# Performance work log

Hardware: AMD Instinct MI355X
Metric: run time of the kernel (lower is better)

Reference implementation:

```python
"""Hybrid streaming-encoder layer: parallel gated branches (Griffin-style merge).

Inputs:  x   (BATCH, SEQ, D_MODEL) float32 residual stream
         mem (BATCH, MEM_LEN, D_MODEL) float32 fixed memory tokens
         per-layer parameters stacked on a leading DEPTH axis.
Output:  (BATCH, SEQ, D_MODEL) float32.

Per layer: h = RMSNorm(x); one combined input projection of h feeds three
branches -- forgetting attention (FoX), an S5 complex-diagonal state-space layer
(+GLU) and a 4-head cross-attention into mem. Each branch output is multiplied
by a SiLU gate of its own width, projected to D_MODEL, the three projections
are merged with per-channel sigmoid gates computed from h, followed by one
output projection and a residual add. A final RMSNorm closes the trunk.
"""
import math
import jax, jax.numpy as jnp
from jax import lax
import numpy as np

D_MODEL = 1024
BATCH = 4
SEQ = 8192
DEPTH = 1

MEM_LEN = 256
EPS = 1e-6
NEG = -1e30

FOX_HEAD_DIM = 64
D_FOX = 3 * D_MODEL // 4
FOX_HEADS = D_FOX // FOX_HEAD_DIM
Q_BLOCK = 128

D_S5 = 3 * D_MODEL // 4
S5_GROUP = 16
S5_GROUPS = D_S5 // S5_GROUP
S5_STATE = 64

D_MEM = D_MODEL // 2
MEM_HEADS = 4
MEM_HEAD_DIM = D_MEM // MEM_HEADS

N_BRANCH = 3
IN_SIZES = (D_FOX, D_FOX, D_FOX, FOX_HEADS, D_FOX,
            D_S5, D_S5,
            D_MEM, D_MEM,
            N_BRANCH * D_MODEL)
N_IN = sum(IN_SIZES)


def rms_norm(x, g):
    xf = x.astype(jnp.float32)
    y = xf * lax.rsqrt(jnp.mean(xf * xf, axis=-1, keepdims=True) + EPS)
    return (y * g.astype(jnp.float32)).astype(x.dtype)


def split_cols(z):
    offs = np.cumsum(np.array(IN_SIZES))[:-1].tolist()
    return jnp.split(z, offs, axis=-1)


def forgetting_attention(q, k, v, log_f):
    """q,k,v: (B,L,H,Dh); log_f: (B,L,H) float32 log forget gates.
    logit[t,s] = q_t.k_s/sqrt(Dh) + F_t - F_s for s<=t, F = cumsum(log_f)."""
    Bn, L, H, Dh = q.shape
    nb = L // Q_BLOCK
    F = jnp.cumsum(log_f, axis=1).transpose(0, 2, 1)
    kh = k.astype(jnp.float32).transpose(0, 2, 1, 3)
    vh = v.astype(jnp.float32).transpose(0, 2, 1, 3)
    qb = (q.astype(jnp.float32) * (Dh ** -0.5)).reshape(Bn, nb, Q_BLOCK, H, Dh).transpose(1, 0, 3, 2, 4)
    Fq = F.reshape(Bn, H, nb, Q_BLOCK).transpose(2, 0, 1, 3)
    starts = jnp.arange(nb, dtype=jnp.int32) * Q_BLOCK
    key_pos = jnp.arange(L, dtype=jnp.int32)

    def block(args):
        qi, Fi, s0 = args
        s = jnp.einsum('bhqd,bhkd->bhqk', qi, kh)
        s = s + Fi[..., None] - F[:, :, None, :]
        qpos = s0 + jnp.arange(Q_BLOCK, dtype=jnp.int32)
        s = jnp.where(key_pos[None, :] <= qpos[:, None], s, NEG)
        p = jax.nn.softmax(s, axis=-1)
        return jnp.einsum('bhqk,bhkd->bhqd', p, vh)

    out = lax.map(block, (qb, Fq, starts))
    return out.transpose(1, 0, 3, 2, 4).reshape(Bn, L, H * Dh).astype(q.dtype)


def s5_ssm(u, lam_re, lam_im, log_step, b_re, b_im, c_re, c_im, d_skip):
    """u: (B,L,D_S5). Groups of S5_GROUP channels drive a complex diagonal state
    of size S5_STATE (MIMO). ZOH discretisation; y = Re(C h) + D*u."""
    Bn, L, _ = u.shape
    f32 = jnp.float32
    uf = u.astype(f32).reshape(Bn, L, S5_GROUPS, S5_GROUP)
    step = jnp.exp(log_step.astype(f32))[:, None]
    lr, li = lam_re.astype(f32), lam_im.astype(f32)
    mag = jnp.exp(lr * step)
    ab_re, ab_im = mag * jnp.cos(li * step), mag * jnp.sin(li * step)
    den = lr * lr + li * li
    nr, ni = ab_re - 1.0, ab_im
    f_re = (nr * lr + ni * li) / den
    f_im = (ni * lr - nr * li) / den
    br, bi = b_re.astype(f32), b_im.astype(f32)
    bb_re = f_re[..., None] * br - f_im[..., None] * bi
    bb_im = f_re[..., None] * bi + f_im[..., None] * br
    x_re = jnp.einsum('gph,blgh->blgp', bb_re, uf)
    x_im = jnp.einsum('gph,blgh->blgp', bb_im, uf)
    a_re = jnp.broadcast_to(ab_re[None, None], (1, L, S5_GROUPS, S5_STATE))
    a_im = jnp.broadcast_to(ab_im[None, None], (1, L, S5_GROUPS, S5_STATE))

    def combine(e1, e2):
        a1r, a1i, b1r, b1i = e1
        a2r, a2i, b2r, b2i = e2
        return (a2r * a1r - a2i * a1i,
                a2r * a1i + a2i * a1r,
                a2r * b1r - a2i * b1i + b2r,
                a2r * b1i + a2i * b1r + b2i)

    _, _, h_re, h_im = lax.associative_scan(combine, (a_re, a_im, x_re, x_im), axis=1)
    y = (jnp.einsum('ghp,blgp->blgh', c_re.astype(f32), h_re)
         - jnp.einsum('ghp,blgp->blgh', c_im.astype(f32), h_im))
    y = y + d_skip.astype(f32).reshape(S5_GROUPS, S5_GROUP) * uf
    return y.reshape(Bn, L, D_S5).astype(u.dtype)


def memory_attention(q, mk, mv):
    """q: (B,L,Hm,Dm); mk,mv: (B,M,Hm,Dm)."""
    Bn, L = q.shape[:2]
    s = jnp.einsum('blhd,bmhd->bhlm', q.astype(jnp.float32), mk.astype(jnp.float32)) * (MEM_HEAD_DIM ** -0.5)
    p = jax.nn.softmax(s, axis=-1)
    o = jnp.einsum('bhlm,bmhd->blhd', p, mv.astype(jnp.float32))
    return o.reshape(Bn, L, D_MEM).astype(q.dtype)


def setup_inputs(seed: int = 0) -> dict:
    key = jax.random.key(seed)
    ks = jax.random.split(key, 24)
    f32 = jnp.float32
    nrm = lambda k, shape, scale: jax.random.normal(k, shape, f32) * scale
    x = nrm(ks[0], (BATCH, SEQ, D_MODEL), 1.0)
    mem = nrm(ks[1], (BATCH, MEM_LEN, D_MODEL), 1.0)
    g_norm = 1.0 + nrm(ks[2], (DEPTH, D_MODEL), 0.02)
    g_mem_norm = 1.0 + nrm(ks[3], (DEPTH, D_MODEL), 0.02)
    g_final = 1.0 + nrm(ks[4], (D_MODEL,), 0.02)
    w_in = nrm(ks[5], (DEPTH, D_MODEL, N_IN), D_MODEL ** -0.5)
    b_forget = jax.random.uniform(ks[6], (DEPTH, FOX_HEADS), f32, 1.0, 4.0)
    b_merge = nrm(ks[7], (DEPTH, N_BRANCH * D_MODEL), 0.01)
    w_mem_kv = nrm(ks[8], (DEPTH, D_MODEL, 2 * D_MEM), D_MODEL ** -0.5)
    lam_re = -0.5 + nrm(ks[9], (DEPTH, S5_GROUPS, S5_STATE), 0.01)
    lam_im = (math.pi * jnp.arange(S5_STATE, dtype=f32))[None, None, :] + nrm(ks[10], (DEPTH, S5_GROUPS, S5_STATE), 0.01)
    log_step = jax.random.uniform(ks[11], (DEPTH, S5_GROUPS), f32, math.log(1e-3), math.log(1e-1))
    s5_b_re = nrm(ks[12], (DEPTH, S5_GROUPS, S5_STATE, S5_GROUP), (2 * S5_GROUP) ** -0.5)
    s5_b_im = nrm(ks[13], (DEPTH, S5_GROUPS, S5_STATE, S5_GROUP), (2 * S5_GROUP) ** -0.5)
    s5_c_re = nrm(ks[14], (DEPTH, S5_GROUPS, S5_GROUP, S5_STATE), (2 * S5_STATE) ** -0.5)
    s5_c_im = nrm(ks[15], (DEPTH, S5_GROUPS, S5_GROUP, S5_STATE), (2 * S5_STATE) ** -0.5)
    s5_d = nrm(ks[16], (DEPTH, D_S5), 1.0)
    w_glu = nrm(ks[17], (DEPTH, D_S5, D_S5), D_S5 ** -0.5)
    b_glu = nrm(ks[18], (DEPTH, D_S5), 0.01)
    w_proj_fox = nrm(ks[19], (DEPTH, D_FOX, D_MODEL), D_FOX ** -0.5)
    w_proj_s5 = nrm(ks[20], (DEPTH, D_S5, D_MODEL), D_S5 ** -0.5)
    w_proj_mem = nrm(ks[21], (DEPTH, D_MEM, D_MODEL), D_MEM ** -0.5)
    w_out = nrm(ks[22], (DEPTH, D_MODEL, D_MODEL), D_MODEL ** -0.5)
    return {"x": x, "mem": mem, "g_norm": g_norm, "g_mem_norm": g_mem_norm, "g_final": g_final,
            "w_in": w_in, "b_forget": b_forget, "b_merge": b_merge, "w_mem_kv": w_mem_kv,
            "lam_re": lam_re, "lam_im": lam_im, "log_step": log_step,
            "s5_b_re": s5_b_re, "s5_b_im": s5_b_im, "s5_c_re": s5_c_re, "s5_c_im": s5_c_im,
            "s5_d": s5_d, "w_glu": w_glu, "b_glu": b_glu,
            "w_proj_fox": w_proj_fox, "w_proj_s5": w_proj_s5, "w_proj_mem": w_proj_mem, "w_out": w_out}


def reference(x, mem, g_norm, g_mem_norm, g_final, w_in, b_forget, b_merge, w_mem_kv,
              lam_re, lam_im, log_step, s5_b_re, s5_b_im, s5_c_re, s5_c_im, s5_d,
              w_glu, b_glu, w_proj_fox, w_proj_s5, w_proj_mem, w_out):
    Bn, L, _ = x.shape
    M = mem.shape[1]
    for l in range(DEPTH):
        h = rms_norm(x, g_norm[l])
        z = h @ w_in[l]
        q, k, v, fl, gf, u, gs, qm, gm, gl = split_cols(z)

        log_f = jax.nn.log_sigmoid(fl.astype(jnp.float32) + b_forget[l].astype(jnp.float32))
        y_fox = forgetting_attention(q.reshape(Bn, L, FOX_HEADS, FOX_HEAD_DIM),
                                     k.reshape(Bn, L, FOX_HEADS, FOX_HEAD_DIM),
                                     v.reshape(Bn, L, FOX_HEADS, FOX_HEAD_DIM), log_f)
        y_fox = y_fox * jax.nn.silu(gf)

        y_s5 = s5_ssm(u, lam_re[l], lam_im[l], log_step[l], s5_b_re[l], s5_b_im[l],
                      s5_c_re[l], s5_c_im[l], s5_d[l])
        y_s5 = jax.nn.gelu(y_s5)
        y_s5 = y_s5 * jax.nn.sigmoid(y_s5 @ w_glu[l] + b_glu[l])
        y_s5 = y_s5 * jax.nn.silu(gs)

        kv = rms_norm(mem, g_mem_norm[l]) @ w_mem_kv[l]
        mk, mv = jnp.split(kv, 2, axis=-1)
        y_mem = memory_attention(qm.reshape(Bn, L, MEM_HEADS, MEM_HEAD_DIM),
                                 mk.reshape(Bn, M, MEM_HEADS, MEM_HEAD_DIM),
                                 mv.reshape(Bn, M, MEM_HEADS, MEM_HEAD_DIM))
        y_mem = y_mem * jax.nn.silu(gm)

        gates = jax.nn.sigmoid(gl + b_merge[l]).reshape(Bn, L, N_BRANCH, D_MODEL)
        merged = (gates[:, :, 0] * (y_fox @ w_proj_fox[l])
                  + gates[:, :, 1] * (y_s5 @ w_proj_s5[l])
                  + gates[:, :, 2] * (y_mem @ w_proj_mem[l]))
        x = x + merged @ w_out[l]
    return rms_norm(x, g_final)
```

## Files before the change

### kernel.hip

```cpp
#include <hip/hip_runtime.h>
#include <hip/hip_cooperative_groups.h>
#include <stdint.h>
#include <stdio.h>
namespace cg = cooperative_groups;

#ifndef COOP
#define COOP 1
#define XCD_MODE 0
#endif

#define DI __device__ __forceinline__
#ifdef ONLY_PHASE
#define PH(n) ((n) == ONLY_PHASE && p.phase_lo <= (n) && (n) <= p.phase_hi)
#else
#define PH(n) (p.phase_lo <= (n) && (n) <= p.phase_hi)
#endif
#define SYNC_BEFORE(n)                                        \
  if (p.phase_lo < (n) && (n) <= p.phase_hi) {                \
    xcd_barrier(xb);                                          \
  }
typedef unsigned short u16;
using bf16x8 = __attribute__((ext_vector_type(8))) short;
using f32x4 = __attribute__((ext_vector_type(4))) float;
using u32x4 = __attribute__((ext_vector_type(4))) unsigned;
// ... 68 lines not shown
  float e = __expf(2.f * z);
  float th = 1.f - 2.f / (e + 1.f);
  return 0.5f * x * (1.f + th);
}
DI float wave_sum(float v) {
#pragma unroll
  for (int o = 32; o > 0; o >>= 1) v += __shfl_xor(v, o);
  return v;
}
DI f32x4 mfma16(bf16x8 a, bf16x8 b, f32x4 c) { return __builtin_amdgcn_mfma_f32_16x16x32_bf16(a, b, c, 0, 0, 0); }

template <bool SWAP, int DEPTH = 1, bool LEAN = false, bool NEXTPF = false>
DI void gemm_core(f32x4 (&acc)[4][4], const u16* __restrict__ A, int lda, const u16* __restrict__ Bt, int ldb, int K, char* smem,
                  bool preloaded = false, const u16* An = nullptr, int ldan = 0, const u16* Btn = nullptr, int ldbn = 0) {
  const int tid = threadIdx.x, lane = tid & 63, w = tid >> 6, wr = w >> 1, wc = w & 1, l15 = lane & 15, g = lane >> 4;
  const int lrow = tid >> 3, lch = tid & 7;
  const char* ap = (const char*)A;
  const char* bp = (const char*)Bt;
  const unsigned aoff = (unsigned)(lrow * lda + lch * 8) * 2u;
  const unsigned boff = (unsigned)(lrow * ldb + lch * 8) * 2u;
  u32x4 ra0[4], rb0[4], ra1[4], rb1[4];
  const int nk = K >> 6;
#define G_LOAD(RA, RB, KT)                                                        \
  _Pragma("unroll") for (int c = 0; c < 4; ++c) {                                 \
    RA[c] = *(const u32x4*)(ap + ((size_t)c * 64 * lda + (KT) * 128) + aoff);     \
    RB[c] = *(const u32x4*)(bp + ((size_t)c * 64 * ldb + (KT) * 128) + boff);     \
  }
#define G_STORE(RA, RB, BO)                                                       \
  _Pragma("unroll") for (int c = 0; c < 4; ++c) {                                 \
    *(u32x4*)(wbase + (BO) + c * 32 * 128) = RA[c];                               \
    *(u32x4*)(wbase + (BO) + 16384 + c * 32 * 128) = RB[c];                       \
  }
#define G_COMPUTE_FULL(BO)                                                             \
  {                                                                               \
    bf16x8 af[2][4], bfr[2][4];                                                   \
    _Pragma("unroll") for (int i = 0; i < 4; ++i) af[0][i] = *(const bf16x8*)(ard0 + (BO) + i * 16 * 128);  \
    _Pragma("unroll") for (int j = 0; j < 4; ++j) bfr[0][j] = *(const bf16x8*)(brd0 + (BO) + j * 16 * 128); \
    _Pragma("unroll") for (int i = 0; i < 4; ++i) af[1][i] = *(const bf16x8*)(ard1 + (BO) + i * 16 * 128);  \
    _Pragma("unroll") for (int j = 0; j < 4; ++j) bfr[1][j] = *(const bf16x8*)(brd1 + (BO) + j * 16 * 128); \
    __builtin_amdgcn_sched_barrier(0);                                            \
    __builtin_amdgcn_s_setprio(1);                                                \
    _Pragma("unroll") for (int s = 0; s < 2; ++s)                                 \
      _Pragma("unroll") for (int i = 0; i < 4; ++i)                               \
        _Pragma("unroll") for (int j = 0; j < 4; ++j)                             \
          acc[i][j] = SWAP ? mfma16(bfr[s][j], af[s][i], acc[i][j]) : mfma16(af[s][i], bfr[s][j], acc[i][j]); \
    __builtin_amdgcn_s_setprio(0);                                                \
  }
#define G_COMPUTE_LEAN(BO)                                                        \
  _Pragma("unroll") for (int s = 0; s < 2; ++s) {                                 \
    bf16x8 af[4];                                                                 \
    _Pragma("unroll") for (int i = 0; i < 4; ++i) af[i] = *(const bf16x8*)((s ? ard1 : ard0) + (BO) + i * 16 * 128);  \
    _Pragma("unroll") for (int j = 0; j < 4; ++j) {                               \
      const bf16x8 bfr = *(const bf16x8*)((s ? brd1 : brd0) + (BO) + j * 16 * 128);   \
      _Pragma("unroll") for (int i = 0; i < 4; ++i)                               \
        acc[i][j] = SWAP ? mfma16(bfr, af[i], acc[i][j]) : mfma16(af[i], bfr, acc[i][j]); \
    }                                                                             \
  }
#define G_COMPUTE(BO) if constexpr (LEAN) { G_COMPUTE_LEAN(BO) } else { G_COMPUTE_FULL(BO) }
  char* wbase = smem + lrow * 128 + ((lch ^ ((lrow >> 1) & 7)) << 4);
  const int hsw = l15 >> 1;
  const char* ard0 = smem + (wr * 64 + l15) * 128 + ((g ^ hsw) << 4);
  const char* ard1 = smem + (wr * 64 + l15) * 128 + (((4 + g) ^ hsw) << 4);
  const char* brd0 = smem + 16384 + (wc * 64 + l15) * 128 + ((g ^ hsw) << 4);
  const char* brd1 = smem + 16384 + (wc * 64 + l15) * 128 + (((4 + g) ^ hsw) << 4);
  if constexpr (DEPTH == 2) {
    G_LOAD(ra0, rb0, 0);
    G_LOAD(ra1, rb1, 1);
    G_STORE(ra0, rb0, 0);
    __syncthreads();
    for (int kt = 0; kt < nk; kt += 2) {
      if (kt + 2 < nk) G_LOAD(ra0, rb0, kt + 2);
      __builtin_amdgcn_sched_barrier(0);
      G_COMPUTE(0);
      __builtin_amdgcn_sched_barrier(0);
      G_STORE(ra1, rb1, 32768);
      __syncthreads();
      if (kt + 3 < nk) G_LOAD(ra1, rb1, kt + 3);
      __builtin_amdgcn_sched_barrier(0);
      G_COMPUTE(32768);
      __builtin_amdgcn_sched_barrier(0);
      if (kt + 2 < nk) G_STORE(ra0, rb0, 0);
      __syncthreads();
    }
  } else if constexpr (LEAN) {
#define G_LOADH(P, OFF, LD, KT)                                                   \
  _Pragma("unroll") for (int c = 0; c < 4; ++c) ra0[c] = *(const u32x4*)((P) + ((size_t)c * 64 * (LD) + (KT) * 128) + (OFF));
#define G_STOREH(BO)                                                              \
  _Pragma("unroll") for (int c = 0; c < 4; ++c) *(u32x4*)(wbase + (BO) + c * 32 * 128) = ra0[c];
#define G_COMPUTE_S(BO, S)                                                        \
  {                                                                               \
    bf16x8 af[4];                                                                 \
    _Pragma("unroll") for (int i = 0; i < 4; ++i) af[i] = *(const bf16x8*)((S ? ard1 : ard0) + (BO) + i * 16 * 128);  \
    _Pragma("unroll") for (int j = 0; j < 4; ++j) {                               \
      const bf16x8 bfr = *(const bf16x8*)((S ? brd1 : brd0) + (BO) + j * 16 * 128);   \
      _Pragma("unroll") for (int i = 0; i < 4; ++i)                               \
        acc[i][j] = SWAP ? mfma16(bfr, af[i], acc[i][j]) : mfma16(af[i], bfr, acc[i][j]); \
    }                                                                             \
  }
#define G_HALF(CUR, NXT, KTN)                                                     \
  {                                                                               \
    const int ktn_ = (KTN) < nk ? (KTN) : nk - 1;                                 \
    G_LOADH(ap, aoff, lda, ktn_)                                                  \
    __builtin_amdgcn_sched_barrier(0);                                            \
    G_COMPUTE_S(CUR, 0)                                                           \
    __builtin_amdgcn_sched_barrier(0);                                            \
    G_STOREH(NXT)                                                                 \
    G_LOADH(bp, boff, ldb, ktn_)                                                  \
    __builtin_amdgcn_sched_barrier(0);                                            \
    G_COMPUTE_S(CUR, 1)                                                           \
    __builtin_amdgcn_sched_barrier(0);                                            \
    G_STOREH((NXT) + 16384)                                                       \
    __syncthreads();                                                              \
  }
    G_LOADH(ap, aoff, lda, 0)
    G_STOREH(0)
    G_LOADH(bp, boff, ldb, 0)
    G_STOREH(16384)
    __syncthreads();
    for (int kt = 0; kt < nk; kt += 2) {
      G_HALF(0, 32768, kt + 1)
      G_HALF(32768, 0, kt + 2)
    }
#undef G_LOADH
#undef G_STOREH
#undef G_COMPUTE_S
#undef G_HALF
  } else {
    const int grow = w * 8 + (lane >> 3);
    const int glc = (lane & 7) ^ ((w * 4 + (lane >> 4)) & 7);
    const unsigned gaoff = (unsigned)(grow * lda + glc * 8) * 2u;
    const unsigned gboff = (unsigned)(grow * ldb + glc * 8) * 2u;
    char* gl = smem + w * 1024 + lane * 16;
#define G_GLDS(KT, BO)                                                            \
  _Pragma("unroll") for (int c = 0; c < 4; ++c) {                                 \
    __builtin_amdgcn_global_load_lds((const unsigned*)(ap + ((size_t)c * 64 * lda + (size_t)(KT) * 128) + gaoff),          \
                                     (unsigned*)(gl + (BO) + c * 4096), 16, 0, 0);                                          \
    __builtin_amdgcn_global_load_lds((const unsigned*)(bp + ((size_t)c * 64 * ldb + (size_t)(KT) * 128) + gboff),          \
                                     (unsigned*)(gl + (BO) + 16384 + c * 4096), 16, 0, 0);                                  \
  }
    if (!(NEXTPF && preloaded)) {
      G_GLDS(0, 0)
      __syncthreads();
    }
    for (int kt = 0; kt < nk; kt += 2) {
      G_GLDS(kt + 1, 32768)
      __builtin_amdgcn_sched_barrier(0);
      G_COMPUTE(0);
      __syncthreads();
      if constexpr (!NEXTPF) {
        const int k2 = (kt + 2 < nk) ? kt + 2 : nk - 1;
        G_GLDS(k2, 0)
      } else if (kt + 2 < nk) {
        G_GLDS(kt + 2, 0)
      } else if (An) {
        const char* apn = (const char*)An;
        const char* bpn = (const char*)Btn;
        const unsigned gan = (unsigned)(grow * ldan + glc * 8) * 2u;
        const unsigned gbn = (unsigned)(grow * ldbn + glc * 8) * 2u;
#pragma unroll
        for (int c = 0; c < 4; ++c) {
          __builtin_amdgcn_global_load_lds((const unsigned*)(apn + ((size_t)c * 64 * ldan) + gan), (unsigned*)(gl + c * 4096), 16, 0, 0);
          __builtin_amdgcn_global_load_lds((const unsigned*)(bpn + ((size_t)c * 64 * ldbn) + gbn), (unsigned*)(gl + 16384 + c * 4096), 16, 0, 0);
        }
      }
      __builtin_amdgcn_sched_barrier(0);
      G_COMPUTE(32768);
      __syncthreads();
    }
#undef G_GLDS
  }
#undef G_LOAD
#undef G_STORE
#undef G_COMPUTE
#undef G_COMPUTE_FULL
#undef G_COMPUTE_LEAN
}

DI void zero_acc(f32x4 (&acc)[4][4]) {
#pragma unroll
  for (int i = 0; i < 4; ++i)
#pragma unroll
    for (int j = 0; j < 4; ++j) acc[i][j] = f32x4{0.f, 0.f, 0.f, 0.f};
}

DI void swz(int v, int NT, int GN, int& mt, int& nt) {
#if XCD_MODE == 0
  int xcd = v & 7, j = v >> 3;
#else
  int xcd = (v & 511) >> 6, j = ((v >> 9) << 6) + (v & 63);
#endif
  int per_mg = 8 * NT;
  int mg = j / per_mg, r = j - mg * per_mg;
  int ng = r / (8 * GN), wv = r - ng * (8 * GN);
  mt = xcd * 32 + mg * 8 + (wv & 7);
  nt = ng * GN + (wv >> 3);
}

DI void epi_rowmajor(const f32x4 (&acc)[4][4], u16* dst, int ld, int m0, int c0, int mode, char* smem) {
  const int tid = threadIdx.x, lane = tid & 63, w = tid >> 6, wr = w >> 1, wc = w & 1, l15 = lane & 15, g = lane >> 4;
#pragma unroll
  for (int i = 0; i < 4; ++i) {
    const int row = wr * 64 + i * 16 + l15;
#pragma unroll
    for (int j = 0; j < 4; ++j) {
      f32x4 v = acc[i][j];
      if (mode == 1) { v[0] *= QSCALE; v[1] *= QSCALE; v[2] *= QSCALE; v[3] *= QSCALE; }
      else if (mode == 2) { v[0] = siluf_(v[0]); v[1] = siluf_(v[1]); v[2] = siluf_(v[2]); v[3] = siluf_(v[3]); }
      u32x2 o = {pack2(v[0], v[1]), pack2(v[2], v[3])};
      *(u32x2*)(smem + row * 272 + (wc * 64 + j * 16 + g * 4) * 2) = o;
// ... 414 lines not shown
  const int nblk = gridDim.x, bid = blockIdx.x;
  char* ws = p.ws;
  XcdBarrier xb;
  xb.bar = (unsigned*)(ws + OFF_CTL + 4096); xb.x = 0; xb.st = (volatile unsigned*)(smem + 73712);
  if (p.phase_lo < p.phase_hi) {
    if (threadIdx.x < 2) xb.st[threadIdx.x] = 0u;
    __syncthreads();
    xb = xcd_barrier_post((unsigned*)(ws + OFF_CTL + 4096), (volatile unsigned*)(smem + 73712));
    grid.sync();
  }
  u16* hbuf = (u16*)(ws + OFF_H);
  u16* qbuf = (u16*)(ws + OFF_Q);
  u16* gfbuf = (u16*)(ws + OFF_GF);
  u16* ubuf = (u16*)(ws + OFF_U);
  u16* gsbuf = (u16*)(ws + OFF_GS);
  u16* ys5a = (u16*)(ws + OFF_YS5A);
  u16* qmbuf = (u16*)(ws + OFF_QM);
  u16* gmbuf = (u16*)(ws + OFF_GM);
  u16* merged = (u16*)(ws + OFF_MERGED);
  u16* WinT = (u16*)(ws + OFF_WINT);
  u16* WglT = (u16*)(ws + OFF_WGLT);
  u16* WkvT = (u16*)(ws + OFF_WKVT);
  u16* WoutT = (u16*)(ws + OFF_WOUTT);
  u16* WpfT = (u16*)(ws + OFF_WPFT);
  u16* WpsT = (u16*)(ws + OFF_WPST);
  u16* WpmT = (u16*)(ws + OFF_WPMT);
  u16* WgluT = (u16*)(ws + OFF_WGLUT);
  u16* memn = (u16*)(ws + OFF_MEMN);
  u16* mkbuf = (u16*)(ws + OFF_MK);
  u16* mvT = (u16*)(ws + OFF_MVT);
  float* logf = (float*)(ws + OFF_LOGF);
  float* Fbuf = (float*)(ws + OFF_F);
  float2* abar = (float2*)(ws + OFF_S5AB);
  float* bbar = (float*)(ws + OFF_S5BB);
  float2* Sst = (float2*)(ws + OFF_S5S);
  float* part = (float*)(ws + OFF_PART);
  unsigned* ctl = (unsigned*)(ws + OFF_CTL);
  u16* kbuf = (u16*)p.out;
  u16* vT = (u16*)((char*)p.out + 48 * MiB);

  {
    if (PH(0)) {
      TIDVARS
      if (bid == 0 && tid < 128) ctl[tid] = 0u;
      float* tile = (float*)smem;
      for (int ti = bid; ti < 3344; ti += nblk) {
        const float* src; int ld, col0, K; u16* dst; int tt;
        if (ti < 576) { src = p.w_in; ld = 8716; col0 = 0; K = 1024; dst = WinT; tt = ti; }
        else if (ti < 1408) { src = p.w_in; ld = 8716; col0 = 2316; K = 1024; dst = WinT + (size_t)2304 * KLD; tt = ti - 576; }
        else if (ti < 2176) { src = p.w_in; ld = 8716; col0 = 5644; K = 1024; dst = WglT; tt = ti - 1408; }
        else if (ti < 2432) { src = p.w_mem_kv; ld = 1024; col0 = 0; K = 1024; dst = WkvT; tt = ti - 2176; }
        else if (ti < 2688) { src = p.w_out; ld = 1024; col0 = 0; K = 1024; dst = WoutT; tt = ti - 2432; }
        else if (ti < 2880) { src = p.w_pf; ld = 1024; col0 = 0; K = 768; dst = WpfT; tt = ti - 2688; }
        else if (ti < 3072) { src = p.w_ps; ld = 1024; col0 = 0; K = 768; dst = WpsT; tt = ti - 2880; }
        else if (ti < 3200) { src = p.w_pm; ld = 1024; col0 = 0; K = 512; dst = WpmT; tt = ti - 3072; }
        else { src = p.w_glu; ld = 768; col0 = 0; K = 768; dst = WgluT; tt = ti - 3200; }
        const int nkt = K >> 6;
        const int dld = (K == 1024) ? KLD : K;
        const int k0 = (tt % nkt) * 64, n0 = (tt / nkt) * 64;
#pragma unroll 4
        for (int i = 0; i < 16; ++i) {
          int k = i * 4 + w, n = lane;
          tile[k * 65 + n] = src[(size_t)(k0 + k) * ld + col0 + n0 + n];
        }
        __syncthreads();
#pragma unroll 4
        for (int i = 0; i < 16; ++i) {
          int n = i * 4 + w, k = lane;
          dst[(size_t)(n0 + n) * dld + k0 + k] = f2bf(tile[k * 65 + n]);
        }
        __syncthreads();
      }
      float* wfl = (float*)smem;
      for (int idx = tid; idx < 12288; idx += 256) {
        int k = idx / 12, j = idx - k * 12;
        wfl[j * 1024 + k] = p.w_in[(size_t)k * 8716 + 2304 + j];
      }
      __syncthreads();
      for (int row = bid * 4 + w; row < T_ + 1024; row += nblk * 4) {
        const bool isx = row < T_;
        const float* src = isx ? p.x + (size_t)row * 1024 : p.mem + (size_t)(row - T_) * 1024;
        const float* gsrc = isx ? p.g_norm : p.g_mem_norm;
        u16* dst = isx ? hbuf + (size_t)row * KLD : memn + (size_t)(row - T_) * KLD;
        float4 xv[4];
        float ss = 0.f;
#pragma unroll
        for (int i = 0; i < 4; ++i) {
          xv[i] = *(const float4*)(src + i * 256 + lane * 4);
          ss += xv[i].x * xv[i].x + xv[i].y * xv[i].y + xv[i].z * xv[i].z + xv[i].w * xv[i].w;
        }
        ss = wave_sum(ss);
        const float rstd = rsqrtf(ss * (1.f / 1024.f) + 1e-6f);
#pragma unroll
        for (int i = 0; i < 4; ++i) {
          float4 gv = *(const float4*)(gsrc + i * 256 + lane * 4);
          xv[i].x *= rstd * gv.x; xv[i].y *= rstd * gv.y; xv[i].z *= rstd * gv.z; xv[i].w *= rstd * gv.w;
          u32x2 o = {pack2(xv[i].x, xv[i].y), pack2(xv[i].z, xv[i].w)};
          *(u32x2*)(dst + i * 256 + lane * 4) = o;
        }
        if (isx) {
          float myfl = 0.f;
#pragma unroll
          for (int j = 0; j < 12; ++j) {
            float a = 0.f;
#pragma unroll
            for (int i = 0; i < 4; ++i) {
              float4 wv = *(const float4*)(wfl + j * 1024 + i * 256 + lane * 4);
              a += xv[i].x * wv.x + xv[i].y * wv.y + xv[i].z * wv.z + xv[i].w * wv.w;
            }
            a = wave_sum(a);
            if (lane == j) myfl = a;
          }
          if (lane < 12) {
            float xx = myfl + p.b_forget[lane];
            float lf = fminf(xx, 0.f) - log1pf(__expf(-fabsf(xx)));
            const int b = row >> 13, t = row & (L_ - 1);
            logf[(size_t)(b * 12 + lane) * L_ + t] = lf;
          }
        }
      }
      {
        const int gid = bid * 256 + tid;
        if (gid < 3072) {
          const int g = gid >> 6;
          const float step = expf(p.log_step[g]);
          const float lr = p.lam_re[gid], li = p.lam_im[gid];
          const float mag = expf(lr * step);
          const float ar = mag * cosf(li * step), ai = mag * sinf(li * step);
          const float den = lr * lr + li * li;
          const float nr = ar - 1.f, ni = ai;
          const float fr = (nr * lr + ni * li) / den, fi = (ni * lr - nr * li) / den;
          abar[gid] = make_float2(ar, ai);
#pragma unroll
          for (int h = 0; h < 16; ++h) {
            const float br = p.b_re[(size_t)gid * 16 + h], bi = p.b_im[(size_t)gid * 16 + h];
            bbar[(size_t)gid * 32 + h] = fr * br - fi * bi;
            bbar[(size_t)gid * 32 + 16 + h] = fr * bi + fi * br;
          }
        }
      }
      __syncthreads();
    }
    SYNC_BEFORE(1);
    if (PH(1)) {
      TIDVARS
      float* sm = (float*)smem;
      for (int seq = bid; seq < 48; seq += nblk) {
        const float* src = logf + (size_t)seq * L_ + tid * 32;
        float* dst = Fbuf + (size_t)seq * L_ + tid * 32;
        float v[32];
#pragma unroll
        for (int i = 0; i < 8; ++i) {
          float4 t = *(const float4*)(src + i * 4);
          v[4 * i] = t.x; v[4 * i + 1] = t.y; v[4 * i + 2] = t.z; v[4 * i + 3] = t.w;
        }
        float run = 0.f;
#pragma unroll
        for (int i = 0; i < 32; ++i) { run += v[i]; v[i] = run; }
        float incl = run;
#pragma unroll
        for (int o = 1; o < 64; o <<= 1) {
          float t = __shfl_up(incl, o);
          if (lane >= o) incl += t;
        }
        if (lane == 63) sm[w] = incl;
        __syncthreads();
        float base = incl - run;
        for (int w2 = 0; w2 < w; ++w2) base += sm[w2];
#pragma unroll
        for (int i = 0; i < 8; ++i) {
          float4 t = make_float4((v[4 * i] + base) * LOG2E, (v[4 * i + 1] + base) * LOG2E, (v[4 * i + 2] + base) * LOG2E, (v[4 * i + 3] + base) * LOG2E);
          *(float4*)(dst + i * 4) = t;
        }
        __syncthreads();
      }
#define P1_V(PN, VOUT)                                                     \
      {                                                                    \
        VOUT = -1;                                                         \
        if (nblk == 512) {                                                 \
          const int i_ = bid >> 3, x_ = bid & 7;                           \
          int j_ = -1;                                                     \
          if ((PN) < 20) j_ = 64 * (PN) + i_;                              \
          else if (i_ < 32 && (PN) < 24) j_ = 1280 + 32 * ((PN) - 20) + i_; \
          else if (i_ < 8 && (PN) == 24) j_ = 1408 + i_;                   \
          if (j_ >= 0) VOUT = j_ * 8 + x_;                                 \
        } else {                                                           \
          const int v_ = bid + (PN) * nblk;                                \
          if (v_ < 11264 + 64) VOUT = v_;                                  \
        }                                                                  \
      }
#define P1_OPS(V, AO, BO_, M0O, N0O, KVO)                                  \
      {                                                                    \
        KVO = (V) >= 11264;                                                \
        if (!KVO) {                                                        \
          int mt_, nt_;                                                    \
          swz((V), 44, 4, mt_, nt_);                                       \
          M0O = mt_ * 128; N0O = nt_ * 128;                                \
          AO = hbuf + (size_t)M0O * KLD; BO_ = WinT + (size_t)N0O * KLD;   \
        } else {                                                           \
          const int kv_ = (V) - 11264;                                     \
          M0O = (kv_ >> 3) * 128; N0O = (kv_ & 7) * 128;                   \
// ... 202 lines not shown
#pragma unroll
        for (int sub = 0; sub < 4; ++sub) {
          uq[sub] = u32x4{0u, 0u, 0u, 0u};
          if (g4 < 2) uq[sub] = *(const u32x4*)(ub0 + (size_t)sub * 16 * 768 + g4 * 8);
          uvq[sub] = *(const u32x2*)(ub0 + (size_t)sub * 16 * 768 + g4 * 4);
        }
        asm volatile("s_waitcnt lgkmcnt(0)" ::: "memory");
#pragma unroll
        for (int sub = 0; sub < 4; ++sub) {
          s5_xsub(uq[sub], ah, al, xs, l15, g4);
          asm volatile("s_waitcnt lgkmcnt(0)" ::: "memory");
#pragma unroll
          for (int tt = 0; tt < 16; ++tt) {
            const float xr = *(const float*)(xs + tt * 528 + lane * 4);
            const float xi = *(const float*)(xs + tt * 528 + 256 + lane * 4);
            const float nhr = ab.x * hr - ab.y * hi + xr;
            const float nhi = ab.x * hi + ab.y * hr + xi;
            hr = nhr; hi = nhi;
            *(u16*)(stt + tt * 272 + lane * 2) = f2bf(hr);
            *(u16*)(stt + tt * 272 + 128 + lane * 2) = f2bf(hi);
          }
          asm volatile("s_waitcnt lgkmcnt(0)" ::: "memory");
          f32x4 y = {0, 0, 0, 0};
#pragma unroll
          for (int s = 0; s < 4; ++s) {
            bf16x8 bfr = *(const bf16x8*)(stt + l15 * 272 + s * 64 + g4 * 16);
            y = mfma16(cf[s], bfr, y);
          }
          const int t = sub * 16 + l15;
          const u32x2 uv = uvq[sub];
          float o0 = gelu_tanh(y[0] + dsk.x * bflo(uv[0]));
          float o1 = gelu_tanh(y[1] + dsk.y * bfhi(uv[0]));
          float o2 = gelu_tanh(y[2] + dsk.z * bflo(uv[1]));
          float o3 = gelu_tanh(y[3] + dsk.w * bfhi(uv[1]));
          u32x2 o = {pack2(o0, o1), pack2(o2, o3)};
          *(u32x2*)(ys5a + ((size_t)(b * L_ + c * 64 + t)) * 768 + g * 16 + g4 * 4) = o;
          asm volatile("s_waitcnt lgkmcnt(0)" ::: "memory");
        }
        }
        __syncthreads();
      }
    }
    SYNC_BEFORE(5);
    if (PH(5)) {
      TIDVARS
      for (int v = bid; v < 256 * 6; v += nblk) {
        int mt, nt;
        swz(v, 6, 6, mt, nt);
        const int m0 = mt * 128, n0 = nt * 128;
        f32x4 acc[4][4];
        zero_acc(acc);
        gemm_core<true>(acc, ys5a + (size_t)m0 * 768, 768, WgluT + (size_t)n0 * 768, 768, 768, smem);
        const int wr = w >> 1, wc = w & 1;
#pragma unroll
        for (int i = 0; i < 4; ++i) {
          const size_t row = (size_t)(m0 + wr * 64 + i * 16 + l15);
#pragma unroll
          for (int j = 0; j < 4; ++j) {
            const int n = n0 + wc * 64 + j * 16 + g4 * 4;
            const float4 bg = *(const float4*)(p.b_glu + n);
            const u32x2 av = *(const u32x2*)(ys5a + row * 768 + n);
            const u32x2 sv = *(const u32x2*)(gsbuf + row * 768 + n);
            float o0 = bflo(av[0]) * sigmoidf_(acc[i][j][0] + bg.x) * bflo(sv[0]);
            float o1 = bfhi(av[0]) * sigmoidf_(acc[i][j][1] + bg.y) * bfhi(sv[0]);
            float o2 = bflo(av[1]) * sigmoidf_(acc[i][j][2] + bg.z) * bflo(sv[1]);
            float o3 = bfhi(av[1]) * sigmoidf_(acc[i][j][3] + bg.w) * bfhi(sv[1]);
            u32x2 o = {pack2(o0, o1), pack2(o2, o3)};
            *(u32x2*)(ubuf + row * 768 + n) = o;
          }
        }
      }
    }
    SYNC_BEFORE(6);
    if (PH(6)) {
      TIDVARS
      for (int v = bid; v < 256 * 8; v += nblk) {
        int mt, nt;
        swz(v, 8, 4, mt, nt);
        const int m0 = mt * 128, n0 = nt * 128;
        const int wr = w >> 1, wc = w & 1;
        char* gstash = ws + OFF_GATE + (size_t)bid * 32768;
        f32x4 accm[4][4];
        zero_acc(accm);
        const unsigned toff = (unsigned)tid * 16u;
#pragma unroll 1
        for (int stp = 0; stp < 6; ++stp) {
          const int br = stp >> 1;
          const u16* Ab; const u16* Wb; int Kb; int ldk;
          if (!(stp & 1)) { Ab = hbuf + (size_t)m0 * KLD; Wb = WglT + (size_t)(br * 1024 + n0) * KLD; Kb = 1024; }
          else if (br == 0) { Ab = qbuf + (size_t)m0 * 768; Wb = WpfT + (size_t)n0 * 768; Kb = 768; }
          else if (br == 1) { Ab = ubuf + (size_t)m0 * 768; Wb = WpsT + (size_t)n0 * 768; Kb = 768; }
          else { Ab = qmbuf + (size_t)m0 * 512; Wb = WpmT + (size_t)n0 * 512; Kb = 512; }
          f32x4 acc[4][4];
          zero_acc(acc);
          ldk = (Kb == 1024) ? KLD : Kb;
          gemm_core<true>(acc, Ab, ldk, Wb, ldk, Kb, smem);
          if (!(stp & 1)) {
#pragma unroll
            for (int j = 0; j < 4; ++j) {
              const float4 bm = *(const float4*)(p.b_merge + br * 1024 + n0 + wc * 64 + j * 16 + g4 * 4);
#pragma unroll
              for (int i = 0; i < 4; i += 2) {
                u32x4 gq = {pack2(sigmoidf_(acc[i][j][0] + bm.x), sigmoidf_(acc[i][j][1] + bm.y)),
                            pack2(sigmoidf_(acc[i][j][2] + bm.z), sigmoidf_(acc[i][j][3] + bm.w)),
                            pack2(sigmoidf_(acc[i + 1][j][0] + bm.x), sigmoidf_(acc[i + 1][j][1] + bm.y)),
                            pack2(sigmoidf_(acc[i + 1][j][2] + bm.z), sigmoidf_(acc[i + 1][j][3] + bm.w))};
                *(u32x4*)(gstash + (j * 2 + (i >> 1)) * 4096 + toff) = gq;
              }
            }
          } else {
#pragma unroll
            for (int j = 0; j < 4; ++j)
#pragma unroll
              for (int i = 0; i < 4; i += 2) {
                const u32x4 gq = *(const u32x4*)(gstash + (j * 2 + (i >> 1)) * 4096 + toff);
                acc[i][j][0] *= bflo(gq[0]); acc[i][j][1] *= bfhi(gq[0]);
                acc[i][j][2] *= bflo(gq[1]); acc[i][j][3] *= bfhi(gq[1]);
                acc[i + 1][j][0] *= bflo(gq[2]); acc[i + 1][j][1] *= bfhi(gq[2]);
                acc[i + 1][j][2] *= bflo(gq[3]); acc[i + 1][j][3] *= bfhi(gq[3]);
                accm[i][j] += acc[i][j];
                accm[i + 1][j] += acc[i + 1][j];
                __builtin_amdgcn_sched_barrier(0);
              }
            if (br == 2) epi_rowmajor_direct(accm, merged, KLD, m0, n0, 0);
          }
        }
      }
    }
    SYNC_BEFORE(7);
    if (PH(7)) {
      TIDVARS
      for (int v = bid; v < 256 * 8; v += nblk) {
        int mt, nt;
        swz(v, 8, 4, mt, nt);
        const int m0 = mt * 128, n0 = nt * 128;
        const int wr = w >> 1, wc = w & 1;
        f32x4 acc[4][4];
        zero_acc(acc);
        gemm_core<true>(acc, merged + (size_t)m0 * KLD, KLD, WoutT + (size_t)n0 * KLD, KLD, 1024, smem);
#pragma unroll
        for (int i = 0; i < 4; ++i) {
          const size_t row = (size_t)(m0 + wr * 64 + i * 16 + l15);
          float ss = 0.f;
#pragma unroll
          for (int j = 0; j < 4; ++j) {
            const int n = n0 + wc * 64 + j * 16 + g4 * 4;
            const float4 xv = *(const float4*)(p.x + row * 1024 + n);
            float4 o = make_float4(xv.x + acc[i][j][0], xv.y + acc[i][j][1], xv.z + acc[i][j][2], xv.w + acc[i][j][3]);
            ss += o.x * o.x + o.y * o.y + o.z * o.z + o.w * o.w;
            *(float4*)(p.out + row * 1024 + n) = o;
          }
          ss += __shfl_xor(ss, 16);
          ss += __shfl_xor(ss, 32);
          if (g4 == 0) part[row * 16 + nt * 2 + wc] = ss;
        }
      }
    }
    SYNC_BEFORE(8);
    if (PH(8)) {
      TIDVARS
      for (int row = bid * 4 + w; row < T_; row += nblk * 8) {
        const int row2 = row + nblk * 4;
        const bool has2 = row2 < T_;
        float ssa = (lane < 16) ? part[(size_t)row * 16 + lane] : 0.f;
        float ssb = (has2 && lane < 16) ? part[(size_t)row2 * 16 + lane] : 0.f;
        float* oa = p.out + (size_t)row * 1024;
        float* ob = p.out + (size_t)(has2 ? row2 : row) * 1024;
        float4 va[4], vb[4];
#pragma unroll
        for (int i = 0; i < 4; ++i) {
          va[i] = *(const float4*)(oa + i * 256 + lane * 4);
          vb[i] = *(const float4*)(ob + i * 256 + lane * 4);
        }
        ssa = wave_sum(ssa);
        ssb = wave_sum(ssb);
        const float ra = rsqrtf(ssa * (1.f / 1024.f) + 1e-6f);
        const float rb = rsqrtf(ssb * (1.f / 1024.f) + 1e-6f);
#pragma unroll
        for (int i = 0; i < 4; ++i) {
          const float4 gv = *(const float4*)(p.g_final + i * 256 + lane * 4);
          va[i].x *= ra * gv.x; va[i].y *= ra * gv.y; va[i].z *= ra * gv.z; va[i].w *= ra * gv.w;
          *(float4*)(oa + i * 256 + lane * 4) = va[i];
          if (has2) {
            vb[i].x *= rb * gv.x; vb[i].y *= rb * gv.y; vb[i].z *= rb * gv.z; vb[i].w *= rb * gv.w;
            *(float4*)(ob + i * 256 + lane * 4) = vb[i];
          }
        }
      }
    }
  }
}

extern "C" void kernel_launch(void* const* d_in, const int* in_sizes, int n_in, void* d_out, int out_size, void* d_ws,
                              size_t ws_size, hipStream_t stream) {
  static int grid_blocks = 0;
  if (!grid_blocks) {
    if (ws_size < WS_END || n_in != 23) {
      fprintf(stderr, "kernel_launch: unexpected ws_size %zu (need %zu) or n_in %d\n", ws_size, (size_t)WS_END, n_in);
      grid_blocks = -1;
      return;
    }
    int dev = 0, cus = 0, per_cu = 0;
    (void)hipGetDevice(&dev);
    (void)hipDeviceGetAttribute(&cus, hipDeviceAttributeMultiprocessorCount, dev);
    (void)hipFuncSetAttribute((const void*)mega, hipFuncAttributeMaxDynamicSharedMemorySize, LDS_BYTES);
// ... 34 lines not shown
```

Measured before the change: 1.812 ms.

## Fuse RMSNorm and forget-gate reductions; keep merge gates in registers

The RMSNorm phase now computes the sum of squares and the 12 forget-gate dot products together, reducing all 13 values with a single transpose-style butterfly shuffle reduction instead of 13 separate wave reductions. It folds the norm gain into x before the dot products and applies rstd afterwards. In the merge phase, the sigmoid gate tiles are kept packed in registers instead of being stashed in global scratch and reloaded, and gemm_core is called with new template arguments. It also deletes the unused LEAN gemm path. Extra live registers could lower occupancy, and the regrouped arithmetic changes rounding slightly.

```diff
diff --git a/kernel.hip b/kernel.hip
--- a/kernel.hip
+++ b/kernel.hip
@@ -174,49 +174,6 @@
       if (kt + 2 < nk) G_STORE(ra0, rb0, 0);
       __syncthreads();
     }
-  } else if constexpr (LEAN) {
-#define G_LOADH(P, OFF, LD, KT)                                                   \
-  _Pragma("unroll") for (int c = 0; c < 4; ++c) ra0[c] = *(const u32x4*)((P) + ((size_t)c * 64 * (LD) + (KT) * 128) + (OFF));
-#define G_STOREH(BO)                                                              \
-  _Pragma("unroll") for (int c = 0; c < 4; ++c) *(u32x4*)(wbase + (BO) + c * 32 * 128) = ra0[c];
-#define G_COMPUTE_S(BO, S)                                                        \
-  {                                                                               \
-    bf16x8 af[4];                                                                 \
-    _Pragma("unroll") for (int i = 0; i < 4; ++i) af[i] = *(const bf16x8*)((S ? ard1 : ard0) + (BO) + i * 16 * 128);  \
-    _Pragma("unroll") for (int j = 0; j < 4; ++j) {                               \
-      const bf16x8 bfr = *(const bf16x8*)((S ? brd1 : brd0) + (BO) + j * 16 * 128);   \
-      _Pragma("unroll") for (int i = 0; i < 4; ++i)                               \
-        acc[i][j] = SWAP ? mfma16(bfr, af[i], acc[i][j]) : mfma16(af[i], bfr, acc[i][j]); \
-    }                                                                             \
-  }
-#define G_HALF(CUR, NXT, KTN)                                                     \
-  {                                                                               \
-    const int ktn_ = (KTN) < nk ? (KTN) : nk - 1;                                 \
-    G_LOADH(ap, aoff, lda, ktn_)                                                  \
-    __builtin_amdgcn_sched_barrier(0);                                            \
-    G_COMPUTE_S(CUR, 0)                                                           \
-    __builtin_amdgcn_sched_barrier(0);                                            \
-    G_STOREH(NXT)                                                                 \
-    G_LOADH(bp, boff, ldb, ktn_)                                                  \
-    __builtin_amdgcn_sched_barrier(0);                                            \
-    G_COMPUTE_S(CUR, 1)                                                           \
-    __builtin_amdgcn_sched_barrier(0);                                            \
-    G_STOREH((NXT) + 16384)                                                       \
-    __syncthreads();                                                              \
-  }
-    G_LOADH(ap, aoff, lda, 0)
-    G_STOREH(0)
-    G_LOADH(bp, boff, ldb, 0)
-    G_STOREH(16384)
-    __syncthreads();
-    for (int kt = 0; kt < nk; kt += 2) {
-      G_HALF(0, 32768, kt + 1)
-      G_HALF(32768, 0, kt + 2)
-    }
-#undef G_LOADH
-#undef G_STOREH
-#undef G_COMPUTE_S
-#undef G_HALF
   } else {
     const int grow = w * 8 + (lane >> 3);
     const int glc = (lane & 7) ^ ((w * 4 + (lane >> 4)) & 7);
@@ -797,41 +754,76 @@
         const float* src = isx ? p.x + (size_t)row * 1024 : p.mem + (size_t)(row - T_) * 1024;
         const float* gsrc = isx ? p.g_norm : p.g_mem_norm;
         u16* dst = isx ? hbuf + (size_t)row * KLD : memn + (size_t)(row - T_) * KLD;
-        float4 xv[4];
-        float ss = 0.f;
+        float4 xv[4], gx[4];
+        float v[16];
+#pragma unroll
+        for (int q = 0; q < 16; ++q) v[q] = 0.f;
 #pragma unroll
         for (int i = 0; i < 4; ++i) {
           xv[i] = *(const float4*)(src + i * 256 + lane * 4);
-          ss += xv[i].x * xv[i].x + xv[i].y * xv[i].y + xv[i].z * xv[i].z + xv[i].w * xv[i].w;
-        }
-        ss = wave_sum(ss);
+          const float4 gv = *(const float4*)(gsrc + i * 256 + lane * 4);
+          gx[i] = make_float4(xv[i].x * gv.x, xv[i].y * gv.y, xv[i].z * gv.z, xv[i].w * gv.w);
+          v[12] += xv[i].x * xv[i].x + xv[i].y * xv[i].y + xv[i].z * xv[i].z + xv[i].w * xv[i].w;
+        }
+        if (isx) {
+#pragma unroll
+          for (int j = 0; j < 12; ++j) {
+#pragma unroll
+            for (int i = 0; i < 4; ++i) {
+              const float4 wv = *(const float4*)(wfl + j * 1024 + i * 256 + lane * 4);
+              v[j] += gx[i].x * wv.x + gx[i].y * wv.y + gx[i].z * wv.z + gx[i].w * wv.w;
+            }
+          }
+        }
+        float w8[8], w4[4], w2[2], w1;
+        {
+          const bool hi = (lane & 32) != 0;
+#pragma unroll
+          for (int q = 0; q < 8; ++q) {
+            const float snd = hi ? v[q] : v[q + 8];
+            const float kp = hi ? v[q + 8] : v[q];
+            w8[q] = kp + __shfl_xor(snd, 32);
+          }
+        }
+        {
+          const bool hi = (lane & 16) != 0;
+#pragma unroll
+          for (int q = 0; q < 4; ++q) {
+            const float snd = hi ? w8[q] : w8[q + 4];
+            const float kp = hi ? w8[q + 4] : w8[q];
+            w4[q] = kp + __shfl_xor(snd, 16);
+          }
+        }
+        {
+          const bool hi = (lane & 8) != 0;
+#pragma unroll
+          for (int q = 0; q < 2; ++q) {
+            const float snd = hi ? w4[q] : w4[q + 2];
+            const float kp = hi ? w4[q + 2] : w4[q];
+            w2[q] = kp + __shfl_xor(snd, 8);
+          }
+        }
+        {
+          const bool hi = (lane & 4) != 0;
+          const float snd = hi ? w2[0] : w2[1];
+          const float kp = hi ? w2[1] : w2[0];
+          w1 = kp + __shfl_xor(snd, 4);
+        }
+        w1 += __shfl_xor(w1, 2);
+        w1 += __shfl_xor(w1, 1);
+        const int ridx = ((lane >> 5) & 1) * 8 + ((lane >> 4) & 1) * 4 + ((lane >> 3) & 1) * 2 + ((lane >> 2) & 1);
+        const float ss = __shfl(w1, 48);
         const float rstd = rsqrtf(ss * (1.f / 1024.f) + 1e-6f);
 #pragma unroll
         for (int i = 0; i < 4; ++i) {
-          float4 gv = *(const float4*)(gsrc + i * 256 + lane * 4);
-          xv[i].x *= rstd * gv.x; xv[i].y *= rstd * gv.y; xv[i].z *= rstd * gv.z; xv[i].w *= rstd * gv.w;
-          u32x2 o = {pack2(xv[i].x, xv[i].y), pack2(xv[i].z, xv[i].w)};
+          u32x2 o = {pack2(gx[i].x * rstd, gx[i].y * rstd), pack2(gx[i].z * rstd, gx[i].w * rstd)};
           *(u32x2*)(dst + i * 256 + lane * 4) = o;
         }
-        if (isx) {
-          float myfl = 0.f;
-#pragma unroll
-          for (int j = 0; j < 12; ++j) {
-            float a = 0.f;
-#pragma unroll
-            for (int i = 0; i < 4; ++i) {
-              float4 wv = *(const float4*)(wfl + j * 1024 + i * 256 + lane * 4);
-              a += xv[i].x * wv.x + xv[i].y * wv.y + xv[i].z * wv.z + xv[i].w * wv.w;
-            }
-            a = wave_sum(a);
-            if (lane == j) myfl = a;
-          }
-          if (lane < 12) {
-            float xx = myfl + p.b_forget[lane];
-            float lf = fminf(xx, 0.f) - log1pf(__expf(-fabsf(xx)));
-            const int b = row >> 13, t = row & (L_ - 1);
-            logf[(size_t)(b * 12 + lane) * L_ + t] = lf;
-          }
+        if (isx && ridx < 12 && (lane & 3) == 0) {
+          float xx = w1 * rstd + p.b_forget[ridx];
+          float lf = fminf(xx, 0.f) - log1pf(__expf(-fabsf(xx)));
+          const int b = row >> 13, t = row & (L_ - 1);
+          logf[(size_t)(b * 12 + ridx) * L_ + t] = lf;
         }
       }
       {
@@ -1200,7 +1192,7 @@
         char* gstash = ws + OFF_GATE + (size_t)bid * 32768;
         f32x4 accm[4][4];
         zero_acc(accm);
-        const unsigned toff = (unsigned)tid * 16u;
+        unsigned gt[4][4][2];
 #pragma unroll 1
         for (int stp = 0; stp < 6; ++stp) {
           const int br = stp >> 1;
@@ -1212,33 +1204,26 @@
           f32x4 acc[4][4];
           zero_acc(acc);
           ldk = (Kb == 1024) ? KLD : Kb;
-          gemm_core<true>(acc, Ab, ldk, Wb, ldk, Kb, smem);
+          gemm_core<true, 1, true>(acc, Ab, ldk, Wb, ldk, Kb, smem);
           if (!(stp & 1)) {
 #pragma unroll
             for (int j = 0; j < 4; ++j) {
               const float4 bm = *(const float4*)(p.b_merge + br * 1024 + n0 + wc * 64 + j * 16 + g4 * 4);
 #pragma unroll
-              for (int i = 0; i < 4; i += 2) {
-                u32x4 gq = {pack2(sigmoidf_(acc[i][j][0] + bm.x), sigmoidf_(acc[i][j][1] + bm.y)),
-                            pack2(sigmoidf_(acc[i][j][2] + bm.z), sigmoidf_(acc[i][j][3] + bm.w)),
-                            pack2(sigmoidf_(acc[i + 1][j][0] + bm.x), sigmoidf_(acc[i + 1][j][1] + bm.y)),
-                            pack2(sigmoidf_(acc[i + 1][j][2] + bm.z), sigmoidf_(acc[i + 1][j][3] + bm.w))};
-                *(u32x4*)(gstash + (j * 2 + (i >> 1)) * 4096 + toff) = gq;
+              for (int i = 0; i < 4; ++i) {
+                gt[i][j][0] = pack2(sigmoidf_(acc[i][j][0] + bm.x), sigmoidf_(acc[i][j][1] + bm.y));
+                gt[i][j][1] = pack2(sigmoidf_(acc[i][j][2] + bm.z), sigmoidf_(acc[i][j][3] + bm.w));
               }
             }
           } else {
 #pragma unroll
             for (int j = 0; j < 4; ++j)
 #pragma unroll
-              for (int i = 0; i < 4; i += 2) {
-                const u32x4 gq = *(const u32x4*)(gstash + (j * 2 + (i >> 1)) * 4096 + toff);
-                acc[i][j][0] *= bflo(gq[0]); acc[i][j][1] *= bfhi(gq[0]);
-                acc[i][j][2] *= bflo(gq[1]); acc[i][j][3] *= bfhi(gq[1]);
-                acc[i + 1][j][0] *= bflo(gq[2]); acc[i + 1][j][1] *= bfhi(gq[2]);
-                acc[i + 1][j][2] *= bflo(gq[3]); acc[i + 1][j][3] *= bfhi(gq[3]);
-                accm[i][j] += acc[i][j];
-                accm[i + 1][j] += acc[i + 1][j];
-                __builtin_amdgcn_sched_barrier(0);
+              for (int i = 0; i < 4; ++i) {
+                accm[i][j][0] += bflo(gt[i][j][0]) * acc[i][j][0];
+                accm[i][j][1] += bfhi(gt[i][j][0]) * acc[i][j][1];
+                accm[i][j][2] += bflo(gt[i][j][1]) * acc[i][j][2];
+                accm[i][j][3] += bfhi(gt[i][j][1]) * acc[i][j][3];
               }
             if (br == 2) epi_rowmajor_direct(accm, merged, KLD, m0, n0, 0);
           }
```

New measurement: 1.761 ms. -2.8%, faster.
